# Performance work log

Hardware: AMD Instinct MI355X
Metric: run time of the kernel (lower is better)

Reference implementation:

```python
import math
import jax
import jax.numpy as jnp
from jax import lax

D_MODEL = 1024
BATCH = 8
SEQ = 2048
DEPTH = 2
DEC_BATCH = 128
DEC_SEQ = 4
PAST_LEN = 16384

HEAD_DIM = 64
N_MIXERS = 4
HEADS = D_MODEL // (N_MIXERS * HEAD_DIM)
RET_DK = HEAD_DIM
RET_DV = HEAD_DIM
GLA_DK = HEAD_DIM // 2
GLA_DV = HEAD_DIM
GLA_GATE_RANK = 16
GLA_GATE_NORM = 16.0
HG_DK = HEAD_DIM
HG_DV = HEAD_DIM
GDN_DK = HEAD_DIM
GDN_DV = HEAD_DIM
CONV_W = 4
GDN_CONV_CH = HEADS * (2 * GDN_DK + GDN_DV)
MIX_WIDTH = HEADS * (RET_DV + GLA_DV + HG_DV + GDN_DV)
D_FF = ((8 * D_MODEL // 3 + 127) // 128) * 128
CHUNK = 64
ROPE_BASE = 10000.0
LN_EPS = 1e-5
RMS_EPS = 1e-6
ALPHA = (2.0 * DEPTH) ** 0.25
DEEPNORM_BETA = (8.0 * DEPTH) ** -0.25
N_MOD = 9
MIX_COLS = (
    HEADS * RET_DK, HEADS * RET_DK, HEADS * RET_DV, HEADS * RET_DV,
    HEADS * GLA_DK, HEADS * GLA_DK, HEADS * GLA_DV, GLA_GATE_RANK, HEADS * GLA_DV,
    HEADS * HG_DK, HEADS * HG_DK, HEADS * HG_DV, HEADS * HG_DV,
    GDN_CONV_CH, HEADS, HEADS, HEADS * GDN_DV,
)
IN_COLS = sum(MIX_COLS)


def _layer_norm(x, g, b):
    xf = x.astype(jnp.float32)
    mu = jnp.mean(xf, axis=-1, keepdims=True)
    var = jnp.mean(jnp.square(xf - mu), axis=-1, keepdims=True)
    y = (xf - mu) * lax.rsqrt(var + LN_EPS)
    return (y * g.astype(jnp.float32) + b.astype(jnp.float32)).astype(x.dtype)


def _rms(x, g=None):
    xf = x.astype(jnp.float32)
    y = xf * lax.rsqrt(jnp.mean(jnp.square(xf), axis=-1, keepdims=True) + RMS_EPS)
    return y if g is None else y * g.astype(jnp.float32)


def _l2norm(x):
    xf = x.astype(jnp.float32)
    return xf * lax.rsqrt(jnp.sum(jnp.square(xf), axis=-1, keepdims=True) + RMS_EPS)


def _rotary(x, pos):
    half = x.shape[-1] // 2
    inv = ROPE_BASE ** (-jnp.arange(half, dtype=jnp.float32) / half)
    ang = pos[:, None] * inv[None, :]
    cos = jnp.cos(ang)[None, :, None, :]
    sin = jnp.sin(ang)[None, :, None, :]
    x1, x2 = x[..., :half], x[..., half:]
    return jnp.concatenate([x1 * cos - x2 * sin, x1 * sin + x2 * cos], axis=-1)


def _swiglu(h, wi, wo):
    a, b = jnp.split(h @ wi, 2, axis=-1)
    return (jax.nn.silu(a) * b) @ wo


def _split_cols(t):
    out, start = [], 0
    for w in MIX_COLS:
        out.append(t[..., start:start + w])
        start += w
    return out


def _chunking(T):
    c = min(CHUNK, T)
    return c, -(-T // c) * c


def _prep(t, tp, c):
    t = jnp.swapaxes(t, 1, 2).astype(jnp.float32)
    b, h, T, d = t.shape
    t = jnp.pad(t, ((0, 0), (0, 0), (0, tp - T), (0, 0)))
    return jnp.moveaxis(t.reshape(b, h, tp // c, c, d), 2, 0)


def _unchunk(o, T):
    nc, b, h, c, d = o.shape
    o = jnp.moveaxis(o, 0, 2).reshape(b, h, nc * c, d)[:, :, :T]
    return jnp.swapaxes(o, 1, 2)


def _gla_scan(q, k, v, g, s0):
    T = q.shape[1]
    c, tp = _chunking(T)
    xs = tuple(_prep(t, tp, c) for t in (q, k, v, g))
    causal = jnp.tril(jnp.ones((c, c), dtype=bool))[:, :, None]

    def step(S, inp):
        qc, kc, vc, gc = inp
        G = jnp.cumsum(gc, axis=2)
        diff = G[:, :, :, None, :] - G[:, :, None, :, :]
        decay = jnp.where(causal, jnp.exp(jnp.where(causal, diff, 0.0)), 0.0)
        att = jnp.einsum('bhtd,bhsd,bhtsd->bhts', qc, kc, decay)
        o = att @ vc + (qc * jnp.exp(G)) @ S
        gl = G[:, :, -1:, :]
        S = jnp.exp(gl[:, :, 0, :, None]) * S + jnp.einsum('bhsd,bhsv->bhdv', kc * jnp.exp(gl - G), vc)
        return S, o

    s, o = lax.scan(step, s0.astype(jnp.float32), xs)
    return _unchunk(o, T), s.astype(s0.dtype)


def _gdn_scan(q, k, v, beta, g, s0):
    T = q.shape[1]
    c, tp = _chunking(T)
    xs = tuple(_prep(t, tp, c) for t in (q, k, v, beta[..., None], g[..., None]))
    incl = jnp.tril(jnp.ones((c, c), dtype=bool))
    strict = jnp.tril(jnp.ones((c, c), dtype=bool), -1)
    eye = jnp.eye(c, dtype=jnp.float32)

    def step(S, inp):
        qc, kc, vc, bc, gc = inp
        G = jnp.cumsum(gc, axis=2)
        diff = G - jnp.swapaxes(G, -1, -2)
        L = jnp.where(incl, jnp.exp(jnp.where(incl, diff, 0.0)), 0.0)
        a = jnp.where(strict, bc * (kc @ jnp.swapaxes(kc, -1, -2)) * L, 0.0)
        tm = eye + a
        u = lax.linalg.triangular_solve(tm, bc * vc, left_side=True, lower=True, unit_diagonal=True)
        w = lax.linalg.triangular_solve(tm, bc * jnp.exp(G) * kc, left_side=True, lower=True, unit_diagonal=True)
        delta = u - w @ S
        o = ((qc @ jnp.swapaxes(kc, -1, -2)) * L) @ delta + (qc * jnp.exp(G)) @ S
        gl = G[:, :, -1:, :]
        S = jnp.exp(gl) * S + jnp.swapaxes(kc * jnp.exp(gl - G), -1, -2) @ delta
        return S, o

    s, o = lax.scan(step, s0.astype(jnp.float32), xs)
    return _unchunk(o, T), s.astype(s0.dtype)


def _causal_conv(u, buf, w):
    T = u.shape[1]
    up = jnp.concatenate([buf.astype(u.dtype), u], axis=1)
    out = sum(up[:, i:i + T] * w[i] for i in range(CONV_W))
    return out, up[:, -(CONV_W - 1):].astype(buf.dtype)


def _token_mixing(h, pos, lb_l, st, l, p):
    B, T, _ = h.shape
    f32 = jnp.float32
    ret_s, gla_s, hg_s, gdn_s, conv_s = st
    (rq, rk, rv, rg, aq, ak, av, alr, ag, hq, hf, hi, hg, dqkv, db, da, dg) = _split_cols(h @ p['w_in'][l])
    heads = lambda t: t.reshape(B, T, HEADS, -1)

    q = _rotary(heads(rq).astype(f32), pos)
    k = _rotary(heads(rk).astype(f32), pos) * RET_DK ** -0.5
    ret_decay = jnp.log(1.0 - 2.0 ** (-5.0 - jnp.arange(HEADS, dtype=f32)))
    g = jnp.broadcast_to(ret_decay[:, None], (B, T, HEADS, RET_DK))
    o_ret, ret_s = _gla_scan(q, k, heads(rv), g, ret_s)
    o_ret = _rms(o_ret) * jax.nn.silu(heads(rg).astype(f32))

    gk = jax.nn.log_sigmoid((alr @ p['gla_wg'][l] + p['gla_bg'][l]).astype(f32)) / GLA_GATE_NORM
    o_gla, gla_s = _gla_scan(heads(aq).astype(f32) * GLA_DK ** -0.5, heads(ak), heads(av), heads(gk), gla_s)
    o_gla = _rms(o_gla, p['gla_norm'][l]) * jax.nn.silu(heads(ag).astype(f32))

    zf = heads(hf.astype(f32))
    lbh = lb_l.reshape(HEADS, HG_DK)
    log_f = jnp.log(lbh + (1.0 - lbh) * jax.nn.sigmoid(zf))
    k_h = (1.0 - lbh) * jax.nn.sigmoid(-zf)
    q_h = jax.nn.silu(heads(hq).astype(f32)) * HG_DK ** -0.5
    o_hg, hg_s = _gla_scan(q_h, k_h, heads(hi), log_f, hg_s)
    o_hg = _rms(o_hg, p['hg_norm'][l]) * jax.nn.silu(heads(hg).astype(f32))

    u, conv_s = _causal_conv(dqkv, conv_s, p['gdn_conv'][l])
    u = jax.nn.silu(u)
    uq, uk, uv = jnp.split(u, [HEADS * GDN_DK, 2 * HEADS * GDN_DK], axis=-1)
    q_d = _l2norm(heads(uq)) * GDN_DK ** -0.5
    k_d = _l2norm(heads(uk))
    beta = jax.nn.sigmoid(db.astype(f32))
    g_d = -jnp.exp(p['gdn_a_log'][l].astype(f32)) * jax.nn.softplus(da.astype(f32) + p['gdn_dt_bias'][l].astype(f32))
    o_gdn, gdn_s = _gdn_scan(q_d, k_d, heads(uv), beta, g_d, gdn_s)
    o_gdn = _rms(o_gdn, p['gdn_norm'][l]) * jax.nn.silu(heads(dg).astype(f32))

    o = jnp.concatenate([t.reshape(B, T, -1) for t in (o_ret, o_gla, o_hg, o_gdn)], axis=-1).astype(h.dtype)
    return o @ p['w_out'][l], (ret_s, gla_s, hg_s, gdn_s, conv_s)


def _layer(x, c, pos, l, st, p, lb):
    mod = jax.nn.silu(c) @ p['ada_w'][l] + p['ada_b'][l]
    sh1, sc1, gt1, sh2, sc2, gt2, sh3, sc3, gt3 = jnp.split(mod[:, None, :], N_MOD, axis=-1)
    h = x * (1.0 + sc1) + sh1
    x = _layer_norm(ALPHA * x + 0.5 * (1.0 + gt1) * _swiglu(h, p['ffn1_wi'][l], p['ffn1_wo'][l]),
                    p['ln_g'][l, 0], p['ln_b'][l, 0])
    h = x * (1.0 + sc2) + sh2
    m, new_st = _token_mixing(h, pos, lb[l], st, l, p)
    x = _layer_norm(ALPHA * x + (1.0 + gt2) * m, p['ln_g'][l, 1], p['ln_b'][l, 1])
    h = x * (1.0 + sc3) + sh3
    x = _layer_norm(ALPHA * x + 0.5 * (1.0 + gt3) * _swiglu(h, p['ffn2_wi'][l], p['ffn2_wo'][l]),
                    p['ln_g'][l, 2], p['ln_b'][l, 2])
    return x, new_st


def _trunk(x, c, pos, states, p, lb):
    new = []
    for l in range(DEPTH):
        x, st = _layer(x, c, pos, l, tuple(s[l] for s in states), p, lb)
        new.append(st)
    return x, tuple(jnp.stack([n[i] for n in new]) for i in range(len(states)))


def setup_inputs(seed: int = 0) -> dict:
    key = jax.random.key(seed)
    ks = jax.random.split(key, 32)
    f32 = jnp.float32
    d = D_MODEL

    def nrm(k, shape, s):
        return jax.random.normal(k, shape, f32) * s

    u_a = jax.random.uniform(ks[26], (DEPTH, HEADS), f32, 1.0, 16.0)
    u_dt = jax.random.uniform(ks[27], (DEPTH, HEADS), f32)
    dt = jnp.exp(u_dt * (math.log(0.1) - math.log(0.001)) + math.log(0.001))
    return {
        'x_prompt': nrm(ks[0], (BATCH, SEQ, d), 1.0),
        'x_sample': nrm(ks[1], (DEC_BATCH, DEC_SEQ, d), 1.0),
        'state_ret': nrm(ks[2], (DEPTH, DEC_BATCH, HEADS, RET_DK, RET_DV), 0.5),
        'state_gla': nrm(ks[3], (DEPTH, DEC_BATCH, HEADS, GLA_DK, GLA_DV), 0.5),
        'state_hgrn': nrm(ks[4], (DEPTH, DEC_BATCH, HEADS, HG_DK, HG_DV), 0.5),
        'state_gdn': nrm(ks[5], (DEPTH, DEC_BATCH, HEADS, GDN_DK, GDN_DV), 0.5),
        'state_gdn_conv': nrm(ks[6], (DEPTH, DEC_BATCH, CONV_W - 1, GDN_CONV_CH), 1.0),
        'c_prompt': nrm(ks[7], (BATCH, d), 1.0),
        'c_sample': nrm(ks[8], (DEC_BATCH, d), 1.0),
        'ada_w': nrm(ks[9], (DEPTH, d, N_MOD * d), 0.1 * d ** -0.5),
        'ada_b': nrm(ks[10], (DEPTH, N_MOD * d), 0.02),
        'ln_g': 1.0 + nrm(ks[11], (DEPTH, 3, d), 0.02),
        'ln_b': nrm(ks[12], (DEPTH, 3, d), 0.02),
        'ffn1_wi': nrm(ks[13], (DEPTH, d, 2 * D_FF), d ** -0.5),
        'ffn1_wo': nrm(ks[14], (DEPTH, D_FF, d), D_FF ** -0.5 * DEEPNORM_BETA),
        'ffn2_wi': nrm(ks[15], (DEPTH, d, 2 * D_FF), d ** -0.5),
# ... rest of the reference not shown
```

## Files before the change

kernel.hip:

```cpp
#include <hip/hip_runtime.h>
#include <hip/hip_cooperative_groups.h>
#include <cstdio>
#include <cstdint>
namespace cg = cooperative_groups;
namespace pg8 {
#define PG8_LAS __attribute__((address_space(3)))
typedef unsigned short bf16_t;
typedef short bf16x8 __attribute__((ext_vector_type(8)));
typedef float f32x4 __attribute__((ext_vector_type(4)));
typedef unsigned u32x4 __attribute__((ext_vector_type(4)));
constexpr int BM = 256, BK = 64, HALF = 128, HTB = HALF * BK * 2  , STAGE_BYTES = 8 * HTB, NXCD = 8, WGM = 8;

__host__ __device__ __forceinline__ int lds_byte(int r, int c) { const int st = (r >> 4) * 2 + (c >> 5), rr = r & 15, cc = c & 31, ob = rr * 64 + cc * 2; return st * 1024 + (ob ^ (((ob >> 9) & 1) << 5)); }
__host__ __device__ __forceinline__ void stage_rc(int b, int& R, int& C) { const int st = b / 1024, sb = b % 1024, swz = sb ^ (((sb >> 9) & 1) << 5); R = (st >> 1) * 16 + swz / 64; C = (st & 1) * 32 + (swz % 64) / 2; }
__host__ __device__ __forceinline__ int perm32(int rho) { const int n = rho >> 4, i = rho & 15; return 8 * (i >> 2) + 4 * n + (i & 3); }

struct Unit { int pm, pn, k0, nt; };
struct Gemm { const bf16_t* A; const bf16_t* Bt; int M, N, K; };

struct StaticOrder {
    int nM, nN, nwg, G, c, ntf;
    __host__ __device__ void init(int M, int N, int G_, int c_, int K_ = 1024) { nM = M / BM; nN = N / BM; nwg = nM * nN; G = G_; c = c_; ntf = K_ / BK; }
    __host__ __device__ bool next(int i, Unit& u) const {
        const long L = (long)i * G + c; if (L >= nwg) return false;
// ... 155 lines not shown
#pragma unroll
                for (int m = 0; m < 4; ++m)
#pragma unroll
                    for (int n = 0; n < 2; ++n) acc[a][b][m][n] = (f32x4){0.f, 0.f, 0.f, 0.f};
        cur = nxt; cA = nA; cB = nB; ++ui;
        if constexpr (ALIGN_EPI) { if (wr == 1) PG8_BAR; }
    }
    PG8_WAIT_V(0);
    if constexpr (!ALIGN_EPI) { if (wr == 0) PG8_BAR; }
    PG8_BAR;
    if constexpr (Epi::AFTER_DRAIN) { E.fused(acc, cur, wr, wc, fr, fq, lds, wid, lane); S.done(cur); }
#undef PG8_SA
#undef PG8_SB
#undef PG8_STAGE
#undef PG8_LDA
#undef PG8_LDB
#undef PG8_MMA
#undef PG8_WAIT_V
#undef PG8_WAIT_L
#undef PG8_BAR
#undef PG8_SCHED
}
}
#define PG8_SP2 true
#define PG8_ALIGN true

constexpr int D = 1024, TP = 2048, BP = 8, BS = 128, TS = 4;
constexpr int MP = BP * TP, MS = BS * TS, M = MP + MS;
constexpr int DFF = 2816, NWI = 2 * DFF, NIN = 3864, NINP = 4096, NMODC = 9216, NB = BP + BS;
constexpr int SBW = 1664, SFW = 396;
constexpr float LN_EPS = 1e-5f, RMS_EPS = 1e-6f;
constexpr float ALPHA = 1.41421356237f;
constexpr int C_RQ = 0, C_RK = 256, C_RV = 512, C_RG = 768, C_AQ = 1024, C_AK = 1152, C_AV = 1280, C_ALR = 1536, C_AG = 1552,
              C_HQ = 1808, C_HF = 2064, C_HI = 2320, C_HG = 2576, C_DQKV = 2832, C_DB = 3600, C_DA = 3604, C_DG = 3608;
constexpr int SB_RQ = 0, SB_RK = 256, SB_AQ = 512, SB_HQ = 640, SB_DQ = 896, SB_DK = 1152, SB_DV = 1408;
constexpr int SF_ADEC = 0, SF_HF = 128, SF_BETA = 384, SF_DDEC = 388, SF_QK = 392;
constexpr size_t O_Y = 0;
constexpr size_t O_PRET = (size_t)M * D;
constexpr size_t O_PGLA = O_PRET + 2ull * BP * 4 * 64 * 64;
constexpr size_t O_PHG = O_PGLA + 2ull * BP * 4 * 32 * 64;
constexpr size_t O_PGDN = O_PHG + 2ull * BP * 4 * 64 * 64;
constexpr size_t O_PCONV = O_PGDN + 2ull * BP * 4 * 64 * 64;
constexpr size_t O_SRET = O_PCONV + 2ull * BP * 3 * 768;
constexpr size_t O_SGLA = O_SRET + 2ull * BS * 4 * 64 * 64;
constexpr size_t O_SHG = O_SGLA + 2ull * BS * 4 * 32 * 64;
constexpr size_t O_SGDN = O_SHG + 2ull * BS * 4 * 64 * 64;
constexpr size_t O_SCONV = O_SGDN + 2ull * BS * 4 * 64 * 64;
constexpr size_t O_END = O_SCONV + 2ull * BS * 3 * 768;

constexpr size_t MiB = 1u << 20;
constexpr size_t WS_ROPE = 1 * MiB;
constexpr size_t WS_AC = 2 * MiB;
constexpr size_t WS_MOD = 3 * MiB;
constexpr size_t WS_W = 13 * MiB;
constexpr size_t W_WI1 = 0, W_WO1 = 11 * MiB, W_WI2 = W_WO1 + 5 * MiB + MiB / 2, W_WO2 = W_WI2 + 11 * MiB, W_WIN = W_WO2 + 5 * MiB + MiB / 2, W_WOUT = W_WIN + 8 * MiB, W_LAYER = 43 * MiB;
constexpr size_t WS_H = WS_W + 2 * W_LAYER;
constexpr size_t WS_BIG = WS_H + 33 * MiB;
constexpr size_t WS_SB = WS_BIG + 132 * MiB;
constexpr size_t WS_SF = WS_SB + 54 * MiB;
constexpr size_t WS_END = WS_SF + 26 * MiB;
static_assert((size_t)M * SBW * 2 <= 54 * MiB && (size_t)M * SFW * 4 <= 26 * MiB && (size_t)M * 4096 * 2 <= 132 * MiB && (size_t)M * D * 2 <= 33 * MiB, "ws map");

constexpr int LDS_BYTES = 147456;
constexpr int NWAVES = 8;

#define GAS __attribute__((address_space(1)))
#define LAS __attribute__((address_space(3)))
typedef unsigned short bf16;
typedef unsigned v4u __attribute__((ext_vector_type(4)));
typedef unsigned v2u __attribute__((ext_vector_type(2)));
typedef float f32x4 __attribute__((ext_vector_type(4)));
typedef float f32x2 __attribute__((ext_vector_type(2)));
#define LDS_WAIT() asm volatile("s_waitcnt lgkmcnt(0)" ::: "memory")

__device__ __forceinline__ float bf2f(unsigned b) { return __uint_as_float(b << 16); }
__device__ __forceinline__ float bflo(unsigned w) { return __uint_as_float(w << 16); }
__device__ __forceinline__ float bfhi(unsigned w) { return __uint_as_float(w & 0xffff0000u); }
__device__ __forceinline__ unsigned pk2(float lo, float hi) { return pg8::cvt_pk_bf16(lo, hi); }
__device__ __forceinline__ float sigmoidf_(float x) { return 1.0f / (1.0f + __expf(-x)); }
__device__ __forceinline__ float siluf_(float x) { return x / (1.0f + __expf(-x)); }
__device__ __forceinline__ float wave_sum(float v) {
#pragma unroll
    for (int o = 1; o < 64; o <<= 1) v += __shfl_xor(v, o);
    return v;
}
template <int CTRL> __device__ __forceinline__ float dppmov(float v) { return __int_as_float(__builtin_amdgcn_update_dpp(0, __float_as_int(v), CTRL, 0xf, 0xf, true)); }
__device__ __forceinline__ float quad_sum(float v) { v += dppmov<0xB1>(v); v += dppmov<0x4E>(v); return v; }
__device__ __forceinline__ float row8_sum(float v) { v += dppmov<0xB1>(v); v += dppmov<0x4E>(v); v += dppmov<0x141>(v); return v; }
__device__ __forceinline__ float row16_sum(float v) { v += dppmov<0xB1>(v); v += dppmov<0x4E>(v); v += dppmov<0x141>(v); v += dppmov<0x140>(v); return v; }

struct Args { const float* in[28]; float* out; unsigned char* ws; };

struct Ctx {
    int tid, lane, wave, gw, NGW;
    LAS unsigned char* lds;
    float* out; unsigned char* ws;
};
template <class T> __device__ __forceinline__ T* fresh_ptr(T* p) {
    unsigned lo = (unsigned)(uintptr_t)p, hi = (unsigned)((uintptr_t)p >> 32);
    asm volatile("" : "+v"(lo), "+v"(hi));
    lo = __builtin_amdgcn_readfirstlane(lo); hi = __builtin_amdgcn_readfirstlane(hi);
    return (T*)(__attribute__((address_space(1))) T*)(((uintptr_t)hi << 32) | (uintptr_t)lo);
}
__device__ __forceinline__ Ctx make_ctx(const Args& args, LAS unsigned char* lds) {
    Ctx C; int t = threadIdx.x; asm volatile("" : "+v"(t));
    C.tid = t; C.lane = t & 63; C.wave = __builtin_amdgcn_readfirstlane(t >> 6);
// ... 76 lines not shown

constexpr int MISC_OFF = LDS_BYTES - 256;
__device__ __forceinline__ void grid_bar(const Args& args, LAS unsigned char* lds) {
    XcdBarrier b; b.bar = (unsigned*)fresh_ptr(args.ws); b.x = xb_xcc_id(); b.st = (volatile LAS unsigned*)(lds + MISC_OFF);
    xcd_barrier(b);
}

__device__ __forceinline__ float wave_sum2(float v) { v = row16_sum(v); v += __shfl_xor(v, 16); v += __shfl_xor(v, 32); return v; }

namespace pg8 {
struct EpiSwiglu {
    static constexpr bool PERM = true, AFTER_DRAIN = false;
    bf16_t* O; int ldc;
    __device__ __forceinline__ void operator()(const f32x4 (&acc)[2][2][4][2], const Unit& u, int wr, int wc, int fr, int fq) const {
        const int row0 = u.pm * BM + wr * 64 + fr, col0 = u.pn * 128 + wc * 32 + 8 * fq;
#pragma unroll
        for (int ai = 0; ai < 2; ++ai)
#pragma unroll
            for (int m = 0; m < 4; ++m) {
                bf16_t* rowp = O + (size_t)(row0 + ai * HALF + m * 16) * ldc + col0;
                float h[8];
#pragma unroll
                for (int n = 0; n < 2; ++n)
#pragma unroll
                    for (int j = 0; j < 4; ++j) {
                        const float a = acc[ai][0][m][n][j], b = acc[ai][1][m][n][j];
                        const float e = __builtin_amdgcn_exp2f(-1.44269504f * a);
                        h[n * 4 + j] = a * __builtin_amdgcn_rcpf(1.0f + e) * b;
                    }
                u32x4 w; w.x = cvt_pk_bf16(h[0], h[1]); w.y = cvt_pk_bf16(h[2], h[3]); w.z = cvt_pk_bf16(h[4], h[5]); w.w = cvt_pk_bf16(h[6], h[7]);
                *(u32x4*)rowp = w;
            }
    }
};
struct EpiPlain {
    static constexpr bool PERM = true, AFTER_DRAIN = false;
    bf16_t* O; int ldc;
    __device__ __forceinline__ void operator()(const f32x4 (&acc)[2][2][4][2], const Unit& u, int wr, int wc, int fr, int fq) const {
        const int row0 = u.pm * BM + wr * 64 + fr, col0 = u.pn * BM + wc * 32 + 8 * fq;
#pragma unroll
        for (int ai = 0; ai < 2; ++ai)
#pragma unroll
            for (int m = 0; m < 4; ++m) {
                bf16_t* rowp = O + (size_t)(row0 + ai * HALF + m * 16) * ldc + col0;
#pragma unroll
                for (int bj = 0; bj < 2; ++bj) { const f32x4 v0 = acc[ai][bj][m][0], v1 = acc[ai][bj][m][1];
                    u32x4 w; w.x = cvt_pk_bf16(v0[0], v0[1]); w.y = cvt_pk_bf16(v0[2], v0[3]); w.z = cvt_pk_bf16(v1[0], v1[1]); w.w = cvt_pk_bf16(v1[2], v1[3]);
                    *(u32x4*)(rowp + bj * HALF) = w; }
            }
    }
};
struct EpiRes {
    static constexpr bool PERM = false, AFTER_DRAIN = false;
    float* X; float* PART; const float* gate; float scale; int ntf;
    __device__ __forceinline__ void operator()(const f32x4 (&acc)[2][2][4][2], const Unit& u, int wr, int wc, int fr, int fq) const {
        const int col0 = u.pn * BM + wc * 32 + 4 * fq;
        const bool full = (u.nt == ntf);
        float* pbase = PART + (size_t)(u.k0 / SplitOrder::PK) * (512 * 1024);
#pragma unroll
        for (int ai = 0; ai < 2; ++ai)
#pragma unroll
            for (int m = 0; m < 4; ++m) {
                const int r = u.pm * BM + ai * HALF + wr * 64 + m * 16 + fr;
                const int bi = r < 16384 ? (r >> 11) : 8 + ((r - 16384) >> 2);
                const float* gp = gate + (size_t)bi * 9216;
                float* xo = full ? X + (size_t)r * 1024 : pbase + (size_t)(r - 16384) * 1024;
#pragma unroll
                for (int bj = 0; bj < 2; ++bj)
#pragma unroll
                    for (int n = 0; n < 2; ++n) {
                        const int c = col0 + bj * HALF + n * 16;
                        const f32x4 gv = *(const f32x4*)(gp + c);
                        f32x4 o = (gv * scale + scale) * acc[ai][bj][m][n];
                        if (full) o += *(const f32x4*)(xo + c);
                        *(f32x4*)(xo + c) = o;
                    }
                asm volatile("" ::: "memory");
            }
    }
};
struct EpiMod {
    static constexpr bool PERM = false, AFTER_DRAIN = false;
    float* MODp; const float* ada_b;
    __device__ __forceinline__ void operator()(const f32x4 (&acc)[2][2][4][2], const Unit& u, int wr, int wc, int fr, int fq) const {
        const int col0 = u.pn * BM + wc * 32 + 4 * fq;
        const int l = (u.pn * BM) / 9216;
#pragma unroll
        for (int ai = 0; ai < 2; ++ai)
#pragma unroll
            for (int m = 0; m < 4; ++m) {
                const int r = u.pm * BM + ai * HALF + wr * 64 + m * 16 + fr;
                if (r < 136) {
#pragma unroll
                    for (int bj = 0; bj < 2; ++bj)
#pragma unroll
                        for (int n = 0; n < 2; ++n) {
                            const int c = col0 + bj * HALF + n * 16;
                            const f32x4 o = acc[ai][bj][m][n] + *(const f32x4*)(ada_b + c);
                            *(f32x4*)(MODp + (size_t)(l * 136 + r) * 9216 + (c - l * 9216)) = o;
                        }
                }
            }
    }
};
}

__device__ __forceinline__ void transpose_item(const float* W, int K, int N, bf16* WT, int dest_row0, LAS float* scr, int k0, int n0, int lane) {
    const int nn = n0 + (lane & 31); const bool ok = nn < N;
    float tv[32];
#pragma unroll
    for (int i = 0; i < 32; ++i) { const int kk = 2 * i + (lane >> 5); tv[i] = ok ? W[(size_t)(k0 + kk) * N + nn] : 0.f; }
#pragma unroll
    for (int i = 0; i < 32; ++i) { const int kk = 2 * i + (lane >> 5); scr[kk * 33 + (lane & 31)] = tv[i]; }
    LDS_WAIT();
    const int c = lane & 7;
#pragma unroll
    for (int j = 0; j < 4; ++j) { const int n = (lane >> 3) + 8 * j; const LAS float* s = scr + (8 * c) * 33 + n;
        v4u o; o.x = pk2(s[0 * 33], s[1 * 33]); o.y = pk2(s[2 * 33], s[3 * 33]); o.z = pk2(s[4 * 33], s[5 * 33]); o.w = pk2(s[6 * 33], s[7 * 33]);
        *(v4u*)(WT + (size_t)(dest_row0 + n) * K + k0 + 8 * c) = o; }
    LDS_WAIT();
}

constexpr int I_WI = 16 * 176, I_WO = 44 * 32, I_WIN = 16 * 121, I_WOUT = 16 * 32, I_ADA = 16 * 288;
constexpr int I_MAIN = 2 * I_WI + 2 * I_WO + I_WIN + I_WOUT, I_LAYER = I_MAIN + I_ADA;
__device__ __forceinline__ void convert_item(const Args& args, unsigned char* ws, int l, int r, LAS float* scr, int lane) {
    unsigned char* wl = ws + WS_W + (size_t)l * W_LAYER;
    if (r < 2 * (I_WI + I_WO)) {
        const int f = r / (I_WI + I_WO); r -= f * (I_WI + I_WO);
        if (r < I_WI) {
            const int kb = r / 176, nb = r % 176, n0 = nb * 32;
            const int half = n0 / DFF, j = n0 - half * DFF, t = j >> 7, jj = j & 127;
            transpose_item((f ? args.in[15] : args.in[13]) + (size_t)l * D * NWI, D, NWI, (bf16*)(wl + (f ? W_WI2 : W_WI1)), 256 * t + 128 * half + jj, scr, kb * 64, n0, lane);
        } else { r -= I_WI;
            const int kb = r / 32, nb = r % 32;
            transpose_item((f ? args.in[16] : args.in[14]) + (size_t)l * DFF * D, DFF, D, (bf16*)(wl + (f ? W_WO2 : W_WO1)), nb * 32, scr, kb * 64, nb * 32, lane);
        }
        return;
    }
    r -= 2 * (I_WI + I_WO);
    if (r < I_WIN) { const int kb = r / 121, nb = r % 121;
        transpose_item(args.in[17] + (size_t)l * D * NIN, D, NIN, (bf16*)(wl + W_WIN), nb * 32, scr, kb * 64, nb * 32, lane); return; }
    r -= I_WIN;
    if (r < I_WOUT) { const int kb = r / 32, nb = r % 32;
        transpose_item(args.in[27] + (size_t)l * D * D, D, D, (bf16*)(wl + W_WOUT), nb * 32, scr, kb * 64, nb * 32, lane); return; }
    r -= I_WOUT;
    { const int kb = r / 288, nb = r % 288;
        transpose_item(args.in[9] + (size_t)l * D * NMODC, D, NMODC, (bf16*)(ws + WS_BIG), l * NMODC + nb * 32, scr, kb * 64, nb * 32, lane); }
}

__device__ __forceinline__ void p0_prologue(const Args& args, LAS unsigned char* lds_) {
    const Ctx C = make_ctx(args, lds_);
    LAS float* scr = (LAS float*)(C.lds + C.wave * 16384);
    for (int it = C.gw; it < 2 * I_ADA; it += C.NGW) convert_item(args, C.ws, it / I_ADA, I_MAIN + it % I_ADA, scr, C.lane);
    const int gt = C.gw * 64 + C.lane, NGT = C.NGW * 64;
    for (int i = gt; i < 2 * 224 * 128; i += NGT) { const int l = i / (224 * 128), rr = (i / 128) % 224, ch = i & 127;
        *(v4u*)(C.ws + WS_W + (size_t)l * W_LAYER + W_WIN + ((size_t)(3872 + rr) * 1024 + ch * 8) * 2) = (v4u){0u, 0u, 0u, 0u}; }
    for (int i = gt; i < 256 * 256; i += NGT) { const int row = i >> 8, c4 = (i & 255) * 4;
        v2u o = (v2u){0u, 0u};
        if (row < NB) { const float* src = row < BP ? args.in[7] + (size_t)row * D : args.in[8] + (size_t)(row - BP) * D; const f32x4 v = *(const f32x4*)(src + c4);
            o.x = pk2(siluf_(v.x), siluf_(v.y)); o.y = pk2(siluf_(v.z), siluf_(v.w)); }
        *(v2u*)(C.ws + WS_AC + ((size_t)row * D + c4) * 2) = o; }
    for (int i = gt; i < 2052 * 32; i += NGT) { const int p = i >> 5, j = i & 31; const double pos = p < 2048 ? (double)p : (double)(16384 + (p - 2048));
        double inv = 1.0; for (int q = 0; q < j; ++q) inv *= 0.7498942093324559;
        const double ang = pos * inv; const double n = rint(ang * 0.15915494309189535);
        const float rr = (float)((ang - n * 6.283185307179586) - n * 2.4492935982947064e-16);
        ((f32x2*)(C.ws + WS_ROPE))[i] = (f32x2){__cosf(rr), __sinf(rr)}; }
}

__device__ __forceinline__ void p1_convert(const Args& args, LAS unsigned char* lds_) {
    const Ctx C = make_ctx(args, lds_);
    if ((int)blockIdx.x < 72) return;
    LAS float* scr = (LAS float*)(C.lds + C.wave * 16384);
    constexpr int I_F0 = I_WI + I_WO, I_P0 = I_F0 + I_WIN;
    for (int it = ((int)blockIdx.x - 72) * NWAVES + C.wave; it < I_P0; it += 184 * NWAVES) {
        if (it < I_F0) convert_item(args, C.ws, 0, it, scr, C.lane);
        else convert_item(args, C.ws, 0, 2 * I_F0 + (it - I_F0), scr, C.lane);
    }
}

__device__ __forceinline__ void p2_modulate0(const Args& args, LAS unsigned char* lds_) {
    const Ctx C = make_ctx(args, lds_);
    const float* MOD = (const float*)(C.ws + WS_MOD); bf16* H = (bf16*)(C.ws + WS_H);
    for (int r = C.gw; r < M; r += C.NGW) {
        const float* xr = r < MP ? args.in[0] + (size_t)r * D : args.in[1] + (size_t)(r - MP) * D;
        const float* modr = MOD + (size_t)batch_of_row(r) * NMODC;
#pragma unroll
        for (int j = 0; j < 4; ++j) { const int c = (C.lane + 64 * j) * 4;
            const f32x4 v = *(const f32x4*)(xr + c), sh = *(const f32x4*)(modr + c), sc = *(const f32x4*)(modr + 1024 + c);
            const f32x4 h = v * (sc + 1.0f) + sh;
            *(f32x4*)(C.out + (size_t)r * D + c) = v * ALPHA;
            *(v2u*)(H + (size_t)r * D + c) = (v2u){pk2(h.x, h.y), pk2(h.z, h.w)}; }
    }
}

__device__ __forceinline__ void ln_phase(const Args& args, LAS unsigned char* lds_, int l, int which, bool write_h, int hl, int shc, int npart, float xscale) {
    const Ctx C = make_ctx(args, lds_);
    const float* MOD = (const float*)(C.ws + WS_MOD); bf16* H = (bf16*)(C.ws + WS_H);
    const float* g = args.in[11] + (size_t)(l * 3 + which) * D; const float* b = args.in[12] + (size_t)(l * 3 + which) * D;
    f32x4 nv[4];
    if (C.gw < M) {
#pragma unroll
        for (int j = 0; j < 4; ++j) nv[j] = *(const f32x4*)(C.out + (size_t)C.gw * D + (C.lane + 64 * j) * 4); }
#pragma unroll 1
    for (int r = C.gw; r < M; r += C.NGW) {
        float* xr = C.out + (size_t)r * D;
        f32x4 v[4]; float s = 0.f;
#pragma unroll
        for (int j = 0; j < 4; ++j) v[j] = nv[j];
        if (r + C.NGW < M) {
#pragma unroll
            for (int j = 0; j < 4; ++j) nv[j] = *(const f32x4*)(xr + (size_t)C.NGW * D + (C.lane + 64 * j) * 4); }
        if (r >= MP) { const float* pp = (const float*)(C.ws + WS_SB) + (size_t)(r - MP) * D;
#pragma unroll 1
            for (int p = 0; p < npart; ++p, pp += 512 * 1024) {
#pragma unroll
                for (int j = 0; j < 4; ++j) v[j] += *(const f32x4*)(pp + (C.lane + 64 * j) * 4); } }
#pragma unroll
        for (int j = 0; j < 4; ++j) s += (v[j].x + v[j].y) + (v[j].z + v[j].w);
        const float mean = wave_sum2(s) * (1.f / D); float s2 = 0.f;
#pragma unroll
        for (int j = 0; j < 4; ++j) { v[j] = v[j] - mean; s2 += (v[j].x * v[j].x + v[j].y * v[j].y) + (v[j].z * v[j].z + v[j].w * v[j].w); }
        const float rstd = 1.f / sqrtf(wave_sum2(s2) * (1.f / D) + LN_EPS);
        const float* modr = MOD + (size_t)(hl * NB + batch_of_row(r)) * NMODC + shc * 1024;
#pragma unroll
        for (int j = 0; j < 4; ++j) { const int c = (C.lane + 64 * j) * 4;
            const f32x4 xn = v[j] * rstd * *(const f32x4*)(g + c) + *(const f32x4*)(b + c);
            *(f32x4*)(xr + c) = xn * xscale;
            if (write_h) { const f32x4 sh = *(const f32x4*)(modr + c), sc = *(const f32x4*)(modr + 1024 + c); const f32x4 h = xn * (sc + 1.0f) + sh;
                *(v2u*)(H + (size_t)r * D + c) = (v2u){pk2(h.x, h.y), pk2(h.z, h.w)}; }
        }
    }
}

struct PrepRaw { unsigned short rq1[4], rq2[4], rk1[4], rk2[4], aq[2], hf[4], hq[4], dx[12], db, da; v4u alr0, alr1; };
__device__ __forceinline__ void prep_load(PrepRaw& x, const bf16* P, int lane) {
    const int j = lane & 31;
#pragma unroll
    for (int h = 0; h < 4; ++h) { x.rq1[h] = P[C_RQ + h * 64 + j]; x.rq2[h] = P[C_RQ + h * 64 + 32 + j]; x.rk1[h] = P[C_RK + h * 64 + j]; x.rk2[h] = P[C_RK + h * 64 + 32 + j]; }
    x.alr0 = *(const v4u*)(P + C_ALR); x.alr1 = *(const v4u*)(P + C_ALR + 8);
#pragma unroll
    for (int i = 0; i < 2; ++i) x.aq[i] = P[C_AQ + lane + 64 * i];
#pragma unroll
    for (int i = 0; i < 4; ++i) { x.hf[i] = P[C_HF + lane + 64 * i]; x.hq[i] = P[C_HQ + lane + 64 * i]; }
#pragma unroll
    for (int i = 0; i < 12; ++i) x.dx[i] = P[C_DQKV + lane + 64 * i];
    x.db = P[C_DB + (lane & 3)]; x.da = P[C_DA + (lane & 3)];
}

__device__ __forceinline__ void prep_phase(const Args& args, LAS unsigned char* lds_, int l) {
    const Ctx C = make_ctx(args, lds_);
    const bf16* PROJ = (const bf16*)(C.ws + WS_BIG); bf16* SB = (bf16*)(C.ws + WS_SB); float* SF = (float*)(C.ws + WS_SF);
    const f32x2* ROPE = (const f32x2*)(C.ws + WS_ROPE);
    const int lane = C.lane;
    const float* wg = args.in[18] + (size_t)l * 16 * 128; const float* bg = args.in[19] + (size_t)l * 128;
    const float* cw = args.in[21] + (size_t)l * 4 * 768;
    LAS float* lwg = (LAS float*)C.lds; LAS float* lcw = lwg + 16 * 128;
    for (int i = C.tid; i < 16 * 128; i += NWAVES * 64) lwg[i] = wg[i];
    for (int i = C.tid; i < 4 * 768; i += NWAVES * 64) lcw[i] = cw[i];
    __syncthreads();
    constexpr int CH = 9;
    const int r0 = C.gw * CH, r1 = min(r0 + CH, M);
    if (r0 >= M) return;
    float lbv[4];
#pragma unroll
    for (int i = 0; i < 4; ++i) { lbv[i] = 0.f; if (l == 1) lbv[i] = 1.0f / (1.0f + expf(args.in[20][lane + 64 * i] - args.in[20][256 + lane + 64 * i])); }
    const float a_neg = -expf(args.in[22][l * 4 + (lane & 3)]), dtb = args.in[23][l * 4 + (lane & 3)];
    const float bg0 = bg[lane], bg1 = bg[lane + 64];
    float w1[12], w2[12], w3[12];
    auto load_window = [&](int r) {
        const bool isp = r < MP; const int rs = r - MP; const int b = isp ? (r >> 11) : (rs >> 2), t = isp ? (r & 2047) : (rs & 3);
        const float* cst = args.in[6] + ((size_t)(l * BS + b) * 3) * 768;
#pragma unroll
        for (int i = 0; i < 12; ++i) { const int ch = lane + 64 * i; const bf16* Pc = PROJ + (size_t)r * NINP + C_DQKV + ch;
            w1[i] = t >= 1 ? bf2f(Pc[-1 * NINP]) : (isp ? 0.f : cst[2 * 768 + ch]);
            w2[i] = t >= 2 ? bf2f(Pc[-2 * NINP]) : (isp ? 0.f : cst[(1 + t) * 768 + ch]);
            w3[i] = t >= 3 ? bf2f(Pc[-3 * NINP]) : (isp ? 0.f : cst[t * 768 + ch]); }
    };
    PrepRaw A; prep_load(A, PROJ + (size_t)r0 * NINP, lane);
    load_window(r0);
#pragma unroll 1
// ... 256 lines not shown
#pragma unroll
                for (int i = 1; i < DH / 2; ++i) { a = __builtin_elementwise_fma(k2[i], S2[i], a); bq_ = __builtin_elementwise_fma(q2[i], S2[i], bq_); }
                const float ks_ = row8_sum(a.x + a.y) * bd.y, qs_ = row8_sum(bq_.x + bq_.y) * bd.y;
                const float uu = bd.x * (vv_ - ks_);
                o[0] = __builtin_fmaf(bd.z, uu, qs_);
                const f32x2 de2 = (f32x2){bd.y, bd.y}, uu2 = (f32x2){uu, uu};
#pragma unroll
                for (int i = 0; i < DH / 2; ++i) S2[i] = __builtin_elementwise_fma(S2[i], de2, k2[i] * uu2);
            } else {
                const f32x2 v2 = (f32x2){vv_, vv_};
#pragma unroll
                for (int i = 0; i < DH / 2; ++i) {
                    f32x2 dec2;
                    if constexpr (KIND == 0) dec2 = (f32x2){rdec, rdec}; else dec2 = f2[i];
                    S2[i] = __builtin_elementwise_fma(S2[i], dec2, k2[i] * v2);
                }
            }
            if constexpr (KIND != 3)
            { f32x2 a = q2[0] * S2[0];
#pragma unroll
              for (int i = 1; i < DH / 2; ++i) a = __builtin_elementwise_fma(q2[i], S2[i], a);
              o[0] = row8_sum(a.x + a.y); }
#pragma unroll
            for (int vv = 0; vv < R; ++vv) okeep[vv] = (dl == uu_) ? o[vv] : okeep[vv];
            X = Y;
        }
        {
            GAS bf16* o_ = op + (size_t)(c * CT + ub + dl) * D;
            if constexpr (R == 1) *o_ = (bf16)(pk2(okeep[0], 0.f) & 0xffffu);
            if constexpr (R == 2) *(GAS unsigned*)o_ = pk2(okeep[0], okeep[1]);
            if constexpr (R == 4) *(GAS v2u*)o_ = (v2u){pk2(okeep[0], okeep[1]), pk2(okeep[2], okeep[3])};
        }
        }
    };
    stage_load(s0, 0); stage_write(s0, 0);
#pragma unroll 1
    for (int c = 0; c < nch; c += 2) {
        stage_load(s0, min(c + 1, nch - 1));
        compute(c, wl);
        stage_write(s0, 1);
        stage_load(s0, min(c + 2, nch - 1));
        compute(c + 1, wl + BUF);
        stage_write(s0, 0);
    }
    const int v0 = slice * NV + rw * R;
#pragma unroll
    for (int i = 0; i < DH / 2; ++i) { sout[(size_t)(d0 + 2 * i) * 64 + v0] = S2[i].x; sout[(size_t)(d0 + 2 * i + 1) * 64 + v0] = S2[i].y; }
}

__device__ __forceinline__ void scan_phase(const Args& args, LAS unsigned char* lds_, int l, int mode = 0) {
    const Ctx C = make_ctx(args, lds_);
    constexpr int NLONG = 1024, NSHORT = BS * 144;
    const int slot = C.wave * 256 + (int)blockIdx.x;
    const int nidle = C.NGW - NLONG;
    for (int it = 0;; ++it) {
        int kind, b, h, slice, row0, T; bool isp;
        if (slot < NLONG) { if (it > 0 || mode == 2) break; isp = true; T = TP;
            const int kk_ = slot >> 8, i = slot & 255; kind = kk_ == 0 ? 3 : (kk_ == 1 ? 0 : (kk_ == 2 ? 2 : 1));
            { const int stream = (i & 7) | ((i >> 6) << 3); slice = (i >> 3) & 7; b = stream >> 2; h = stream & 3; }
            row0 = b * TP;
        } else { const int st = (slot - NLONG) + it * nidle; if (st >= NSHORT || mode == 1) break; isp = false; T = TS;
            b = st / 144; int i = st - b * 144;
            if (i < 64) { kind = 3; h = i >> 4; slice = i & 15; }
            else if (i < 96) { i -= 64; kind = 0; h = i >> 3; slice = i & 7; }
            else if (i < 128) { i -= 96; kind = 2; h = i >> 3; slice = i & 7; }
            else { i -= 128; kind = 1; h = i >> 2; slice = i & 3; }
            row0 = MP + b * TS;
        }
        const int nbat = isp ? BP : BS;
        const size_t sidx = (size_t)((l * nbat + b) * 4 + h);
        if (isp) {
            LAS float* wl = (LAS float*)(C.lds + C.wave * 26624);
            if (kind == 0) scan_long<0, 8, 1>(C, wl, row0, T, h, slice, C.out + O_PRET + sidx * 4096);
            else if (kind == 1) scan_long<1, 4, 1>(C, wl, row0, T, h, slice, C.out + O_PGLA + sidx * 2048);
            else if (kind == 2) scan_long<2, 8, 1>(C, wl, row0, T, h, slice, C.out + O_PHG + sidx * 4096);
            else scan_long<3, 8, 1>(C, wl, row0, T, h, slice, C.out + O_PGDN + sidx * 4096);
        } else {
            if (kind == 0) { scan_task<0, 4, 2>(C, row0, T, h, slice, args.in[2] + sidx * 4096, C.out + O_SRET + sidx * 4096); }
            else if (kind == 1) { scan_task<1, 2, 4>(C, row0, T, h, slice, args.in[3] + sidx * 2048, C.out + O_SGLA + sidx * 2048); }
            else if (kind == 2) { scan_task<2, 4, 2>(C, row0, T, h, slice, args.in[4] + sidx * 4096, C.out + O_SHG + sidx * 4096); }
            else { scan_task<3, 4, 1>(C, row0, T, h, slice, args.in[5] + sidx * 4096, C.out + O_SGDN + sidx * 4096); }
        }
    }
    if (l == 0 && C.wave >= 4 && mode != 1) {
        LAS float* scr = (LAS float*)(C.lds + 4 * 26624 + (C.wave - 4) * 8704);
        constexpr int I_F0 = I_WI + I_WO, I_L0B = I_F0 + I_WOUT;
        for (int it = (C.wave - 4) * 256 + (int)blockIdx.x; it < I_L0B + I_MAIN; it += 1024) {
            if (it < I_F0) convert_item(args, C.ws, 0, I_F0 + it, scr, C.lane);
            else if (it < I_L0B) convert_item(args, C.ws, 0, 2 * I_F0 + I_WIN + (it - I_F0), scr, C.lane);
            else convert_item(args, C.ws, 1, it - I_L0B, scr, C.lane);
        }
    }
}

__device__ __forceinline__ void post_phase(const Args& args, LAS unsigned char* lds_, int l) {
    const Ctx C = make_ctx(args, lds_);
    const bf16* PROJ = (const bf16*)(C.ws + WS_BIG); bf16* H = (bf16*)(C.ws + WS_H);
    const int lane = C.lane, mixer = lane >> 4, cc = (lane & 15) * 16;
    const int gbase = mixer == 0 ? C_RG : mixer == 1 ? C_AG : mixer == 2 ? C_HG : C_DG;
    const float* nw = mixer == 1 ? args.in[24] + l * 64 : mixer == 2 ? args.in[25] + l * 64 : args.in[26] + l * 64;
    float w[16];
#pragma unroll
    for (int i = 0; i < 16; ++i) w[i] = mixer == 0 ? 1.0f : nw[(cc + i) & 63];
    v4u na0, na1, ng0, ng1;
    if (C.gw < M) { const bf16* hp = H + (size_t)C.gw * D + lane * 16; const bf16* gp = PROJ + (size_t)C.gw * NINP + gbase + cc;
        na0 = *(const v4u*)hp; na1 = *(const v4u*)(hp + 8); ng0 = *(const v4u*)gp; ng1 = *(const v4u*)(gp + 8); }
#pragma unroll 1
    for (int r = C.gw; r < M; r += C.NGW) {
        bf16* hp = H + (size_t)r * D + lane * 16; const bf16* gp = PROJ + (size_t)r * NINP + gbase + cc;
        const v4u a0 = na0, a1 = na1, g0 = ng0, g1 = ng1;
        if (r + C.NGW < M) { const bf16* hn = hp + (size_t)C.NGW * D; const bf16* gn = gp + (size_t)C.NGW * NINP;
            na0 = *(const v4u*)hn; na1 = *(const v4u*)(hn + 8); ng0 = *(const v4u*)gn; ng1 = *(const v4u*)(gn + 8); }
        float y[16], g[16];
        const unsigned aw[8] = {a0.x, a0.y, a0.z, a0.w, a1.x, a1.y, a1.z, a1.w}, gw_[8] = {g0.x, g0.y, g0.z, g0.w, g1.x, g1.y, g1.z, g1.w};
        float ss = 0.f;
#pragma unroll
        for (int i = 0; i < 8; ++i) { y[2 * i] = bflo(aw[i]); y[2 * i + 1] = bfhi(aw[i]); g[2 * i] = bflo(gw_[i]); g[2 * i + 1] = bfhi(gw_[i]); ss += y[2 * i] * y[2 * i] + y[2 * i + 1] * y[2 * i + 1]; }
        ss = quad_sum(ss);
        const float rs = rsqrtf(ss * (1.0f / 64.0f) + RMS_EPS);
        unsigned ow[8];
#pragma unroll
        for (int i = 0; i < 8; ++i) ow[i] = pk2(y[2 * i] * rs * w[2 * i] * siluf_(g[2 * i]), y[2 * i + 1] * rs * w[2 * i + 1] * siluf_(g[2 * i + 1]));
        *(v4u*)hp = (v4u){ow[0], ow[1], ow[2], ow[3]}; *(v4u*)(hp + 8) = (v4u){ow[4], ow[5], ow[6], ow[7]};
    }
}

__global__ void __launch_bounds__(NWAVES * 64, 2) mega_fwd(Args args) {
    extern __shared__ __attribute__((aligned(16))) unsigned char lds[];
    cg::grid_group grid = cg::this_grid();
    LAS unsigned char* const LDSP = (LAS unsigned char*)lds;
    const int G = (int)gridDim.x, bx = (int)blockIdx.x;
    if (threadIdx.x < 64) ((LAS unsigned*)(LDSP + MISC_OFF))[threadIdx.x] = 0u;
    __syncthreads();
    (void)xcd_barrier_post((unsigned*)args.ws, (volatile LAS unsigned*)(LDSP + MISC_OFF));
#define FRESH() float* out_ = fresh_ptr(args.out); unsigned char* ws = fresh_ptr(args.ws); \
    float* MOD = (float*)(ws + WS_MOD); bf16* H = (bf16*)(ws + WS_H); bf16* BIG = (bf16*)(ws + WS_BIG); (void)MOD; (void)H; (void)BIG; (void)out_;

    p0_prologue(args, LDSP);
    if (args.ws == nullptr) grid.sync();
    grid_bar(args, LDSP);
    {
        FRESH();
        pg8::Gemm g{(const bf16*)(ws + WS_AC), BIG, 256, 2 * NMODC, D}; pg8::StaticOrder S; S.init(256, 2 * NMODC, G, bx, D);
        pg8::EpiMod E{MOD, args.in[10]};
        pg8::gemm_phase<pg8::EpiMod, pg8::StaticOrder, PG8_ALIGN, PG8_SP2>(LDSP, g, S, E);
    }
    p1_convert(args, LDSP);
    grid_bar(args, LDSP);
    p2_modulate0(args, LDSP);
    grid_bar(args, LDSP);
#pragma unroll 1
    for (int l = 0; l < 2; ++l) {
#pragma unroll 1
        for (int f = 0; f < 2; ++f) {
            if (f == 1) {
                {
                    FRESH();
                    pg8::Gemm g{H, (const bf16*)(ws + WS_W + (size_t)l * W_LAYER + W_WIN), M, NINP, D}; pg8::StaticOrder S; S.init(M, NINP, G, bx, D);
                    pg8::EpiPlain E{BIG, NINP};
                    pg8::gemm_phase<pg8::EpiPlain, pg8::StaticOrder, PG8_ALIGN, PG8_SP2>(LDSP, g, S, E);
                }
                grid_bar(args, LDSP);
                prep_phase(args, LDSP, l);
                grid_bar(args, LDSP);
                scan_phase(args, LDSP, l);
#ifdef PROBE_SCANMODE
                grid_bar(args, LDSP); scan_phase(args, LDSP, l, PROBE_SCANMODE);
#endif
                grid_bar(args, LDSP);
                post_phase(args, LDSP, l);
                grid_bar(args, LDSP);
                {
                    FRESH();
                    pg8::Gemm g{H, (const bf16*)(ws + WS_W + (size_t)l * W_LAYER + W_WOUT), M, D, D}; pg8::SplitOrder S; S.init(D, G, bx);
                    pg8::EpiRes E{out_, (float*)(ws + WS_SB), MOD + (size_t)l * NB * NMODC + 5 * 1024, 1.0f, D / 64};
                    pg8::gemm_phase<pg8::EpiRes, pg8::SplitOrder, PG8_ALIGN, PG8_SP2>(LDSP, g, S, E);
                }
                grid_bar(args, LDSP);
                ln_phase(args, LDSP, l, 1, true, l, 6, 4, ALPHA);
                grid_bar(args, LDSP);
            }
            {
                FRESH();
                pg8::Gemm g{H, (const bf16*)(ws + WS_W + (size_t)l * W_LAYER + (f ? W_WI2 : W_WI1)), M, NWI, D}; pg8::StaticOrder S; S.init(M, NWI, G, bx, D);
                pg8::EpiSwiglu E{BIG, DFF};
                pg8::gemm_phase<pg8::EpiSwiglu, pg8::StaticOrder, PG8_ALIGN, PG8_SP2>(LDSP, g, S, E);
            }
            grid_bar(args, LDSP);
            {
                FRESH();
                pg8::Gemm g{BIG, (const bf16*)(ws + WS_W + (size_t)l * W_LAYER + (f ? W_WO2 : W_WO1)), M, D, DFF}; pg8::SplitOrder S; S.init(DFF, G, bx);
                pg8::EpiRes E{out_, (float*)(ws + WS_SB), MOD + (size_t)l * NB * NMODC + (f ? 8 : 2) * 1024, 0.5f, DFF / 64};
                pg8::gemm_phase<pg8::EpiRes, pg8::SplitOrder, PG8_ALIGN, PG8_SP2>(LDSP, g, S, E);
            }
            grid_bar(args, LDSP);
            if (f == 0) ln_phase(args, LDSP, l, 0, true, l, 3, 11, ALPHA);
            else ln_phase(args, LDSP, l, 2, l == 0, 1, 0, 11, l == 0 ? ALPHA : 1.0f);
            if (!(l == 1 && f == 1)) grid_bar(args, LDSP);
        }
    }
}

extern "C" void kernel_launch(void* const* d_in, const int* in_sizes, int n_in, void* d_out, int out_size, void* d_ws, size_t ws_size, hipStream_t stream) {
    static int grid = 0;
    if (grid == 0) {
        if (n_in != 28 || (size_t)out_size != O_END || ws_size < WS_END) { fprintf(stderr, "kernel_launch: unexpected sizes n_in %d out %d ws %zu (need %zu)\n", n_in, out_size, ws_size, (size_t)WS_END); grid = -1; return; }
        int dev = 0, cus = 0, per_cu = 0;
        hipGetDevice(&dev); hipDeviceGetAttribute(&cus, hipDeviceAttributeMultiprocessorCount, dev);
        hipFuncSetAttribute((const void*)mega_fwd, hipFuncAttributeMaxDynamicSharedMemorySize, LDS_BYTES);
        hipOccupancyMaxActiveBlocksPerMultiprocessor(&per_cu, (const void*)mega_fwd, NWAVES * 64, LDS_BYTES);
        (void)hipGetLastError();
        if (per_cu < 1 || cus < 256) { fprintf(stderr, "kernel_launch: occupancy %d cus %d\n", per_cu, cus); grid = -1; return; }
        grid = 256;
    }
    if (grid < 0) return;
    if (hipMemsetAsync(d_ws, 0, 65536, stream) != hipSuccess) { fprintf(stderr, "memset failed\n"); return; }
    Args a{};
    for (int i = 0; i < 28; ++i) a.in[i] = (const float*)d_in[i];
    a.out = (float*)d_out; a.ws = (unsigned char*)d_ws;
    void* kargs[] = {&a};
    hipError_t e = hipLaunchCooperativeKernel((const void*)mega_fwd, dim3(grid), dim3(NWAVES * 64), kargs, LDS_BYTES, stream);
    if (e != hipSuccess) fprintf(stderr, "cooperative launch failed: %s\n", hipGetErrorString(e));
}
```

Before: 2.726 ms.

## Defer LayerNorm application of residual into next residual GEMM epilogue for prompt rows

LayerNorm phases now store per-row mean/rstd stats and, for prompt rows, skip writing the normalized residual back to the fp32 stream. The following residual GEMM epilogue instead rebuilds the normalized value from the stale residual plus stats, gamma and beta, with the sqrt(2) alpha folded in, before adding the gated product. An identity gamma/beta buffer covers the first layer. This removes a full fp32 write pass over the prompt residual per LN, at the cost of extra loads in the epilogue. Separately, it reserves one more wave per block from the short-scan work for weight conversion.

```diff
diff --git a/kernel.hip b/kernel.hip
--- a/kernel.hip
+++ b/kernel.hip
@@ -231,6 +231,8 @@
 constexpr size_t WS_ROPE = 1 * MiB;
 constexpr size_t WS_AC = 2 * MiB;
 constexpr size_t WS_MOD = 3 * MiB;
+constexpr size_t WS_STATS = 2 * MiB + 512 * 1024;
+constexpr size_t WS_ID = 2 * MiB + 768 * 1024;
 constexpr size_t WS_W = 13 * MiB;
 constexpr size_t W_WI1 = 0, W_WO1 = 11 * MiB, W_WI2 = W_WO1 + 5 * MiB + MiB / 2, W_WO2 = W_WI2 + 11 * MiB, W_WIN = W_WO2 + 5 * MiB + MiB / 2, W_WOUT = W_WIN + 8 * MiB, W_LAYER = 43 * MiB;
 constexpr size_t WS_H = WS_W + 2 * W_LAYER;
@@ -413,7 +415,7 @@
 };
 struct EpiRes {
     static constexpr bool PERM = false, AFTER_DRAIN = false;
-    float* X; float* PART; const float* gate; float scale; int ntf;
+    float* X; float* PART; const float* gate; const float* stats; const float* lg; const float* lb; float scale; int ntf;
     __device__ __forceinline__ void operator()(const f32x4 (&acc)[2][2][4][2], const Unit& u, int wr, int wc, int fr, int fq) const {
         const int col0 = u.pn * BM + wc * 32 + 4 * fq;
         const bool full = (u.nt == ntf);
@@ -426,6 +428,8 @@
                 const int bi = r < 16384 ? (r >> 11) : 8 + ((r - 16384) >> 2);
                 const float* gp = gate + (size_t)bi * 9216;
                 float* xo = full ? X + (size_t)r * 1024 : pbase + (size_t)(r - 16384) * 1024;
+                float mean = 0.f, rs = 0.f;
+                if (full) { const f32x2 st = *(const f32x2*)(stats + 2 * (size_t)r); mean = st.x; rs = st.y * 1.41421356237f; }
 #pragma unroll
                 for (int bj = 0; bj < 2; ++bj)
 #pragma unroll
@@ -433,10 +437,11 @@
                         const int c = col0 + bj * HALF + n * 16;
                         const f32x4 gv = *(const f32x4*)(gp + c);
                         f32x4 o = (gv * scale + scale) * acc[ai][bj][m][n];
-                        if (full) o += *(const f32x4*)(xo + c);
+                        if (full) { const f32x4 y = *(const f32x4*)(xo + c), g4 = *(const f32x4*)(lg + c), b4 = *(const f32x4*)(lb + c);
+                            o += (y - mean) * rs * g4 + b4 * 1.41421356237f; }
                         *(f32x4*)(xo + c) = o;
+                        asm volatile("" ::: "memory");
                     }
-                asm volatile("" ::: "memory");
             }
     }
 };
@@ -516,6 +521,7 @@
     const int gt = C.gw * 64 + C.lane, NGT = C.NGW * 64;
     for (int i = gt; i < 2 * 224 * 128; i += NGT) { const int l = i / (224 * 128), rr = (i / 128) % 224, ch = i & 127;
         *(v4u*)(C.ws + WS_W + (size_t)l * W_LAYER + W_WIN + ((size_t)(3872 + rr) * 1024 + ch * 8) * 2) = (v4u){0u, 0u, 0u, 0u}; }
+    for (int i = gt; i < 2048; i += NGT) ((float*)(C.ws + WS_ID))[i] = i < 1024 ? 1.0f : 0.f;
     for (int i = gt; i < 256 * 256; i += NGT) { const int row = i >> 8, c4 = (i & 255) * 4;
         v2u o = (v2u){0u, 0u};
         if (row < NB) { const float* src = row < BP ? args.in[7] + (size_t)row * D : args.in[8] + (size_t)(row - BP) * D; const f32x4 v = *(const f32x4*)(src + c4);
@@ -545,16 +551,17 @@
     for (int r = C.gw; r < M; r += C.NGW) {
         const float* xr = r < MP ? args.in[0] + (size_t)r * D : args.in[1] + (size_t)(r - MP) * D;
         const float* modr = MOD + (size_t)batch_of_row(r) * NMODC;
+        if (C.lane == 0) *(f32x2*)((float*)(C.ws + WS_STATS) + 2 * (size_t)r) = (f32x2){0.f, 1.0f};
 #pragma unroll
         for (int j = 0; j < 4; ++j) { const int c = (C.lane + 64 * j) * 4;
             const f32x4 v = *(const f32x4*)(xr + c), sh = *(const f32x4*)(modr + c), sc = *(const f32x4*)(modr + 1024 + c);
             const f32x4 h = v * (sc + 1.0f) + sh;
-            *(f32x4*)(C.out + (size_t)r * D + c) = v * ALPHA;
+            *(f32x4*)(C.out + (size_t)r * D + c) = v * (r < MP ? 1.0f : ALPHA);
             *(v2u*)(H + (size_t)r * D + c) = (v2u){pk2(h.x, h.y), pk2(h.z, h.w)}; }
     }
 }
 
-__device__ __forceinline__ void ln_phase(const Args& args, LAS unsigned char* lds_, int l, int which, bool write_h, int hl, int shc, int npart, float xscale) {
+__device__ __forceinline__ void ln_phase(const Args& args, LAS unsigned char* lds_, int l, int which, bool write_h, int hl, int shc, int npart, float xscale, bool write_x) {
     const Ctx C = make_ctx(args, lds_);
     const float* MOD = (const float*)(C.ws + WS_MOD); bf16* H = (bf16*)(C.ws + WS_H);
     const float* g = args.in[11] + (size_t)(l * 3 + which) * D; const float* b = args.in[12] + (size_t)(l * 3 + which) * D;
@@ -582,11 +589,12 @@
 #pragma unroll
         for (int j = 0; j < 4; ++j) { v[j] = v[j] - mean; s2 += (v[j].x * v[j].x + v[j].y * v[j].y) + (v[j].z * v[j].z + v[j].w * v[j].w); }
         const float rstd = 1.f / sqrtf(wave_sum2(s2) * (1.f / D) + LN_EPS);
+        if (C.lane == 0) *(f32x2*)((float*)(C.ws + WS_STATS) + 2 * (size_t)r) = (f32x2){mean, rstd};
         const float* modr = MOD + (size_t)(hl * NB + batch_of_row(r)) * NMODC + shc * 1024;
 #pragma unroll
         for (int j = 0; j < 4; ++j) { const int c = (C.lane + 64 * j) * 4;
             const f32x4 xn = v[j] * rstd * *(const f32x4*)(g + c) + *(const f32x4*)(b + c);
-            *(f32x4*)(xr + c) = xn * xscale;
+            if (write_x || r >= MP) *(f32x4*)(xr + c) = xn * xscale;
             if (write_h) { const f32x4 sh = *(const f32x4*)(modr + c), sc = *(const f32x4*)(modr + 1024 + c); const f32x4 h = xn * (sc + 1.0f) + sh;
                 *(v2u*)(H + (size_t)r * D + c) = (v2u){pk2(h.x, h.y), pk2(h.z, h.w)}; }
         }
@@ -949,14 +957,15 @@
     const Ctx C = make_ctx(args, lds_);
     constexpr int NLONG = 1024, NSHORT = BS * 144;
     const int slot = C.wave * 256 + (int)blockIdx.x;
-    const int nidle = C.NGW - NLONG;
+    const int nidle = C.NGW - NLONG - 256;
     for (int it = 0;; ++it) {
         int kind, b, h, slice, row0, T; bool isp;
         if (slot < NLONG) { if (it > 0 || mode == 2) break; isp = true; T = TP;
             const int kk_ = slot >> 8, i = slot & 255; kind = kk_ == 0 ? 3 : (kk_ == 1 ? 0 : (kk_ == 2 ? 2 : 1));
             { const int stream = (i & 7) | ((i >> 6) << 3); slice = (i >> 3) & 7; b = stream >> 2; h = stream & 3; }
             row0 = b * TP;
-        } else { const int st = (slot - NLONG) + it * nidle; if (st >= NSHORT || mode == 1) break; isp = false; T = TS;
+        } else { if (C.wave < 5) break;
+            const int st = (slot - NLONG - 256) + it * nidle; if (st >= NSHORT || mode == 1) break; isp = false; T = TS;
             b = st / 144; int i = st - b * 144;
             if (i < 64) { kind = 3; h = i >> 4; slice = i & 15; }
             else if (i < 96) { i -= 64; kind = 0; h = i >> 3; slice = i & 7; }
@@ -979,10 +988,10 @@
             else { scan_task<3, 4, 1>(C, row0, T, h, slice, args.in[5] + sidx * 4096, C.out + O_SGDN + sidx * 4096); }
         }
     }
-    if (l == 0 && C.wave >= 4 && mode != 1) {
-        LAS float* scr = (LAS float*)(C.lds + 4 * 26624 + (C.wave - 4) * 8704);
+    if (l == 0 && C.wave >= 5 && mode != 1) {
+        LAS float* scr = (LAS float*)(C.lds + 4 * 26624 + (C.wave - 5) * 8704);
         constexpr int I_F0 = I_WI + I_WO, I_L0B = I_F0 + I_WOUT;
-        for (int it = (C.wave - 4) * 256 + (int)blockIdx.x; it < I_L0B + I_MAIN; it += 1024) {
+        for (int it = (C.wave - 5) * 256 + (int)blockIdx.x; it < I_L0B + I_MAIN; it += 768) {
             if (it < I_F0) convert_item(args, C.ws, 0, I_F0 + it, scr, C.lane);
             else if (it < I_L0B) convert_item(args, C.ws, 0, 2 * I_F0 + I_WIN + (it - I_F0), scr, C.lane);
             else convert_item(args, C.ws, 1, it - I_L0B, scr, C.lane);
@@ -1070,11 +1079,11 @@
                 {
                     FRESH();
                     pg8::Gemm g{H, (const bf16*)(ws + WS_W + (size_t)l * W_LAYER + W_WOUT), M, D, D}; pg8::SplitOrder S; S.init(D, G, bx);
-                    pg8::EpiRes E{out_, (float*)(ws + WS_SB), MOD + (size_t)l * NB * NMODC + 5 * 1024, 1.0f, D / 64};
+                    pg8::EpiRes E{out_, (float*)(ws + WS_SB), MOD + (size_t)l * NB * NMODC + 5 * 1024, (const float*)(ws + WS_STATS), args.in[11] + (size_t)(l * 3) * D, args.in[12] + (size_t)(l * 3) * D, 1.0f, D / 64};
                     pg8::gemm_phase<pg8::EpiRes, pg8::SplitOrder, PG8_ALIGN, PG8_SP2>(LDSP, g, S, E);
                 }
                 grid_bar(args, LDSP);
-                ln_phase(args, LDSP, l, 1, true, l, 6, 4, ALPHA);
+                ln_phase(args, LDSP, l, 1, true, l, 6, 4, ALPHA, false);
                 grid_bar(args, LDSP);
             }
             {
@@ -1087,12 +1096,14 @@
             {
                 FRESH();
                 pg8::Gemm g{BIG, (const bf16*)(ws + WS_W + (size_t)l * W_LAYER + (f ? W_WO2 : W_WO1)), M, D, DFF}; pg8::SplitOrder S; S.init(DFF, G, bx);
-                pg8::EpiRes E{out_, (float*)(ws + WS_SB), MOD + (size_t)l * NB * NMODC + (f ? 8 : 2) * 1024, 0.5f, DFF / 64};
+                const bool first = (l == 0 && f == 0); const int pinst = f ? l * 3 + 1 : l * 3 - 1;
+                pg8::EpiRes E{out_, (float*)(ws + WS_SB), MOD + (size_t)l * NB * NMODC + (f ? 8 : 2) * 1024, (const float*)(ws + WS_STATS),
+                              first ? (const float*)(ws + WS_ID) : args.in[11] + (size_t)pinst * D, first ? (const float*)(ws + WS_ID) + 1024 : args.in[12] + (size_t)pinst * D, 0.5f, DFF / 64};
                 pg8::gemm_phase<pg8::EpiRes, pg8::SplitOrder, PG8_ALIGN, PG8_SP2>(LDSP, g, S, E);
             }
             grid_bar(args, LDSP);
-            if (f == 0) ln_phase(args, LDSP, l, 0, true, l, 3, 11, ALPHA);
-            else ln_phase(args, LDSP, l, 2, l == 0, 1, 0, 11, l == 0 ? ALPHA : 1.0f);
+            if (f == 0) ln_phase(args, LDSP, l, 0, true, l, 3, 11, ALPHA, false);
+            else ln_phase(args, LDSP, l, 2, l == 0, 1, 0, 11, l == 0 ? ALPHA : 1.0f, l == 1);
             if (!(l == 1 && f == 1)) grid_bar(args, LDSP);
         }
     }
```

Measured after the change: 2.694 ms. No clear change (-1.2%).
